# Kernel optimization log

Hardware: AMD Instinct MI355X
Metric: run time of the kernel (lower is better)

## Reference

```python
import jax, jax.numpy as jnp
from jax import lax
import numpy as np

D_MODEL = 1024
BATCH = 4
SEQ = 4096
DEPTH = 4
DEC_BATCH = 8
DEC_SEQ = 8192

N_EVEN = (DEPTH + 1) // 2
N_ODD = DEPTH // 2
NORM_EPS = 1e-6
CHUNK = 64
Q_BLOCK = 128

GLA_HEADS = 4
GLA_DK = D_MODEL // 8
GLA_DV = D_MODEL // 4
GLA_LR = 16
GLA_GATE_NORM = 16.0
GLA_K_TOT = GLA_HEADS * GLA_DK
GLA_V_TOT = GLA_HEADS * GLA_DV

POOL_GROUPS = 4
POOL_WINDOWS = (2, 4, 8, 16)
POOL_DG = D_MODEL // 8
POOL_W = POOL_GROUPS * POOL_DG

MLA_HEADS = 8
MLA_NOPE = D_MODEL // 16
MLA_ROPE = D_MODEL // 32
MLA_DV = D_MODEL // 16
MLA_Q_LORA = 3 * D_MODEL // 8
MLA_KV_LORA = D_MODEL // 4
MLA_W = MLA_HEADS * MLA_DV
ROPE_THETA = 10000.0

ML_HEADS = 4
ML_DH = D_MODEL // 8
ML_W = ML_HEADS * ML_DH

E_SPLITS = (GLA_K_TOT, GLA_K_TOT, GLA_V_TOT, GLA_V_TOT, 2 * GLA_LR, POOL_W, POOL_W)
E_COLS = sum(E_SPLITS)
E_OUT = GLA_V_TOT + POOL_W
O_SPLITS = (MLA_Q_LORA, MLA_KV_LORA, MLA_ROPE, MLA_W, ML_W, ML_W, ML_W, ML_W, 4 * ML_HEADS, ML_W)
O_COLS = sum(O_SPLITS)
O_OUT = MLA_W + ML_W


F32 = jnp.float32


def rmsnorm(x, g):
    xf = x.astype(F32)
    y = xf * lax.rsqrt(jnp.mean(xf * xf, axis=-1, keepdims=True) + NORM_EPS) * g.astype(F32)
    return y.astype(x.dtype)


def head_rmsnorm(o, g):
    y = o * lax.rsqrt(jnp.mean(o * o, axis=-1, keepdims=True) + NORM_EPS) * g.astype(F32)
    B, H, S, d = y.shape
    return y.transpose(0, 2, 1, 3).reshape(B, S, H * d)


def split_cols(z, sizes):
    idx = [int(i) for i in np.cumsum(sizes)[:-1]]
    return jnp.split(z, idx, axis=-1)


def to_heads(t, n_heads):
    B, S, _ = t.shape
    return t.reshape(B, S, n_heads, -1).transpose(0, 2, 1, 3)


def flip_seq(t):
    return jnp.flip(t, axis=2)


def chunk_first(t):
    B, H, S = t.shape[:3]
    t = t.reshape(B, H, S // CHUNK, CHUNK, *t.shape[3:])
    return jnp.moveaxis(t, 2, 0)


def chunk_last(t):
    t = jnp.moveaxis(t, 0, 2)
    B, H, N, L = t.shape[:4]
    return t.reshape(B, H, N * L, *t.shape[4:])


def gla_scan(q, k, v, log_a, inclusive):
    B, H, S, dk = q.shape
    dv = v.shape[-1]
    mask = jnp.tril(jnp.ones((CHUNK, CHUNK), bool), 0 if inclusive else -1)

    def step(state, inp):
        qc, kc, vc, ac = inp
        b = jnp.cumsum(ac, axis=-2)
        b_last = b[..., -1:, :]
        qe = qc * jnp.exp(b)
        a = jnp.einsum('bhid,bhjd->bhij', qe, kc * jnp.exp(-b))
        a = jnp.where(mask, a, 0.0)
        o = jnp.einsum('bhij,bhjv->bhiv', a, vc) + jnp.einsum('bhid,bhdv->bhiv', qe, state)
        state = (jnp.exp(b_last)[..., 0, :, None] * state
                 + jnp.einsum('bhjd,bhjv->bhdv', kc * jnp.exp(b_last - b), vc))
        return state, o

    init = jnp.zeros((B, H, dk, dv), F32)
    _, o = lax.scan(step, init, (chunk_first(q), chunk_first(k), chunk_first(v), chunk_first(log_a)))
    return chunk_last(o)


def mlstm_scan(q, k, v, log_i, log_f, inclusive):
    B, H, S, dk = q.shape
    dv = v.shape[-1]
    mask = jnp.tril(jnp.ones((CHUNK, CHUNK), bool), 0 if inclusive else -1)

    def step(carry, inp):
        C, n, m = carry
        qc, kc, vc, li, lf = inp
        b = jnp.cumsum(lf, axis=-1)
        g = b[..., -1]
        d = jnp.where(mask, b[..., :, None] - b[..., None, :] + li[..., None, :], -jnp.inf)
        inter = b + m[..., None]
        m_t = jnp.maximum(inter, jnp.max(d, axis=-1))
        s = jnp.einsum('bhid,bhjd->bhij', qc, kc) * jnp.exp(d - m_t[..., None])
        e = jnp.exp(inter - m_t)
        num = jnp.einsum('bhij,bhjv->bhiv', s, vc) + e[..., None] * jnp.einsum('bhid,bhdv->bhiv', qc, C)
        den = jnp.sum(s, axis=-1) + e * jnp.einsum('bhid,bhd->bhi', qc, n)
        h = num / jnp.maximum(jnp.abs(den), jnp.exp(-m_t))[..., None]
        lw = g[..., None] - b + li
        m_new = jnp.maximum(g + m, jnp.max(lw, axis=-1))
        wk = jnp.exp(lw - m_new[..., None])
        decay = jnp.exp(g + m - m_new)
        C = decay[..., None, None] * C + jnp.einsum('bhj,bhjd,bhjv->bhdv', wk, kc, vc)
        n = decay[..., None] * n + jnp.einsum('bhj,bhjd->bhd', wk, kc)
        return (C, n, m_new), h

    init = (jnp.zeros((B, H, dk, dv), F32), jnp.zeros((B, H, dk), F32), jnp.zeros((B, H), F32))
    _, h = lax.scan(step, init, (chunk_first(q), chunk_first(k), chunk_first(v),
                                 chunk_first(log_i), chunk_first(log_f)))
    return chunk_last(h)


def multiscale_pool(u, pool_w, pool_scale):
    B, S, _ = u.shape
    ug = u.astype(F32).reshape(B, S, POOL_GROUPS, POOL_DG)
    cs = jnp.concatenate([jnp.zeros_like(ug[:, :1]), jnp.cumsum(ug, axis=1)], axis=1)
    pos = jnp.arange(S)
    outs = []
    for gi, w in enumerate(POOL_WINDOWS):
        lo = jnp.clip(pos - w // 2, 0, S)
        hi = jnp.clip(pos + w // 2, 0, S)
        csg = cs[:, :, gi]
        win_sum = jnp.take(csg, hi, axis=1) - jnp.take(csg, lo, axis=1)
        cnt = (hi - lo).astype(F32)[None, :, None]
        outs.append(win_sum / cnt - ug[:, :, gi])
    pooled = jnp.stack(outs, axis=2)
    mixed = jnp.einsum('bsgc,gcd->bsgd', pooled, pool_w.astype(F32)).reshape(B, S, POOL_W)
    return mixed * pool_scale.astype(F32)


def rope_tables(S):
    inv = ROPE_THETA ** (-jnp.arange(0, MLA_ROPE, 2, dtype=F32) / MLA_ROPE)
    ang = jnp.arange(S, dtype=F32)[:, None] * inv[None, :]
    return jnp.cos(ang), jnp.sin(ang)


def apply_rope(x, cos, sin):
    xf = x.astype(F32)
    x1, x2 = jnp.split(xf, 2, axis=-1)
    return jnp.concatenate([x1 * cos - x2 * sin, x2 * cos + x1 * sin], axis=-1).astype(x.dtype)


def mla_attention(q_nope, q_rope, k_nope, k_rope, v):
    B, S, H, _ = q_nope.shape
    scale = (MLA_NOPE + MLA_ROPE) ** -0.5
    nb = S // Q_BLOCK

    def blocks(t):
        return jnp.moveaxis(t.reshape(B, nb, Q_BLOCK, *t.shape[2:]), 1, 0)

    def attend(qs):
        qn, qr = qs
        s = (jnp.einsum('bqhd,bkhd->bhqk', qn, k_nope, preferred_element_type=F32)
             + jnp.einsum('bqhr,bkr->bhqk', qr, k_rope, preferred_element_type=F32)) * scale
        p = jax.nn.softmax(s, axis=-1)
        return jnp.einsum('bhqk,bkhd->bqhd', p.astype(v.dtype), v)

    o = lax.map(attend, (blocks(q_nope), blocks(q_rope)))
    return jnp.moveaxis(o, 0, 1).reshape(B, S, H * MLA_DV)


def even_layer(h, w_in, a_up, a_bias, gla_norm_g, pool_w, pool_scale, w_out):
    B, S, _ = h.shape
    z = h @ w_in
    q, k, v, gla_gate, a_lr, pool_u, pool_gate = split_cols(z, E_SPLITS)
    q = to_heads(q, GLA_HEADS).astype(F32) * GLA_DK ** -0.5
    k = to_heads(k, GLA_HEADS).astype(F32)
    v = to_heads(v, GLA_HEADS).astype(F32)
    lr_f, lr_b = jnp.split(a_lr, 2, axis=-1)
    log_a_f = jax.nn.log_sigmoid((lr_f @ a_up[0] + a_bias[0]).astype(F32)) / GLA_GATE_NORM
    log_a_b = jax.nn.log_sigmoid((lr_b @ a_up[1] + a_bias[1]).astype(F32)) / GLA_GATE_NORM
    log_a_f = to_heads(log_a_f, GLA_HEADS)
    log_a_b = to_heads(log_a_b, GLA_HEADS)
    o = (gla_scan(q, k, v, log_a_f, True)
         + flip_seq(gla_scan(flip_seq(q), flip_seq(k), flip_seq(v), flip_seq(log_a_b), False)))
    gla_out = head_rmsnorm(o, gla_norm_g).astype(h.dtype) * jax.nn.silu(gla_gate)
    pool_out = multiscale_pool(pool_u, pool_w, pool_scale).astype(h.dtype) * jax.nn.silu(pool_gate)
    return jnp.concatenate([gla_out, pool_out], axis=-1) @ w_out


def odd_layer(h, cos, sin, w_in, q_norm_g, q_up, kv_norm_g, kv_up, if_bias, ml_norm_g, w_out):
    B, S, _ = h.shape
    z = h @ w_in
    cq, ckv, k_rope, mla_gate, mq, mk, mv, mo, mif, ml_gate = split_cols(z, O_SPLITS)
    qh = (rmsnorm(cq, q_norm_g) @ q_up).reshape(B, S, MLA_HEADS, MLA_NOPE + MLA_ROPE)
    q_nope, q_rope = qh[..., :MLA_NOPE], qh[..., MLA_NOPE:]
    kvh = (rmsnorm(ckv, kv_norm_g) @ kv_up).reshape(B, S, MLA_HEADS, MLA_NOPE + MLA_DV)
    k_nope, v_mla = kvh[..., :MLA_NOPE], kvh[..., MLA_NOPE:]
    q_rope = apply_rope(q_rope, cos[:, None, :], sin[:, None, :])
    k_rope = apply_rope(k_rope, cos, sin)
    mla_out = mla_attention(q_nope, q_rope, k_nope, k_rope, v_mla) * jax.nn.silu(mla_gate)
    q = to_heads(mq, ML_HEADS).astype(F32)
    k = to_heads(mk, ML_HEADS).astype(F32) * ML_DH ** -0.5
    v = to_heads(mv, ML_HEADS).astype(F32)
    gates = (mif.astype(F32) + if_bias.astype(F32)).reshape(B, S, 4, ML_HEADS).transpose(2, 0, 3, 1)
    li_f, li_b = gates[0], gates[1]
    lf_f, lf_b = jax.nn.log_sigmoid(gates[2]), jax.nn.log_sigmoid(gates[3])
    hm = (mlstm_scan(q, k, v, li_f, lf_f, True)
          + flip_seq(mlstm_scan(flip_seq(q), flip_seq(k), flip_seq(v), flip_seq(li_b), flip_seq(lf_b), False)))
    ml_out = head_rmsnorm(hm, ml_norm_g) * jax.nn.sigmoid(mo.astype(F32))
    ml_out = ml_out.astype(h.dtype) * jax.nn.silu(ml_gate)
    return jnp.concatenate([mla_out.astype(h.dtype), ml_out], axis=-1) @ w_out


def trunk(x, norm_g, final_norm_g, e_w_in, e_gla_a_up, e_gla_a_bias, e_gla_norm_g, e_pool_w,
          e_pool_scale, e_w_out, o_w_in, o_q_norm_g, o_q_up, o_kv_norm_g, o_kv_up, o_if_bias,
          o_mlstm_norm_g, o_w_out):
    S = x.shape[1]
    cos, sin = rope_tables(S)
    for layer in range(DEPTH):
        h = rmsnorm(x, norm_g[layer])
        i = layer // 2
        if layer % 2 == 0:
            y = even_layer(h, e_w_in[i], e_gla_a_up[i], e_gla_a_bias[i], e_gla_norm_g[i],
                           e_pool_w[i], e_pool_scale[i], e_w_out[i])
        else:
            y = odd_layer(h, cos, sin, o_w_in[i], o_q_norm_g[i], o_q_up[i], o_kv_norm_g[i], o_kv_up[i],
                          o_if_bias[i], o_mlstm_norm_g[i], o_w_out[i])
        x = x + y.astype(x.dtype)
    return rmsnorm(x, final_norm_g)


def setup_inputs(seed: int = 0) -> dict:
    key = jax.random.key(seed)
    ks = jax.random.split(key, 24)
# ... rest of the reference not shown
```

## Files before the change

kernel.hip:

```cpp
#include <hip/hip_runtime.h>
#include <hip/hip_cooperative_groups.h>
#include <cstdio>
namespace cg = cooperative_groups;

#ifndef SINGLE_LAUNCH
#define SINGLE_LAUNCH 1
#endif
#ifndef PHMASK
#define PHMASK 0xFFFF
#endif
#define PH_ON(b) ((PHMASK >> (b)) & 1)
#ifndef PROBE_GEMM
#define PROBE_GEMM 0
#endif
#ifndef PROBE_ATTN
#define PROBE_ATTN 0
#endif
#ifndef PROBE_CHAIN
#define PROBE_CHAIN 0
#endif
#ifndef PROBE_A
#define PROBE_A 0
#endif
#ifndef PROBE_B
// ... 13 lines not shown
constexpr int DM = 1024;
constexpr int NE = 4128, NE_PAD = 4352;
constexpr int NO = 4272, NO_PAD = 4352;
constexpr float EPS = 1e-6f;
constexpr int NPHASE = 26;
constexpr int LDS_BYTES = 72 * 1024;

struct Params {
  const float *x_prompt, *x_sample, *norm_g, *final_norm_g, *e_w_in, *e_a_up, *e_a_bias, *e_gla_norm_g,
      *e_pool_w, *e_pool_scale, *e_w_out, *o_w_in, *o_q_norm_g, *o_q_up, *o_kv_norm_g, *o_kv_up, *o_if_bias,
      *o_ml_norm_g, *o_w_out;
  float* out;
  bf16_t *WinE, *WinO, *WoutE, *WoutO, *QupT, *KVupT, *PoolWT, *AupT;
  int* counters;
  unsigned* bar;
  bf16_t *Qb, *Kt, *VtE, *Gb, *LRb, *PUb, *PGb, *TMP, *QEb, *KdTb;
  float* EB;
  bf16_t *CQb, *CKVb, *KRb, *MGb, *MQb, *MKb, *MKt, *MVt, *MOb, *MLGb, *NUMIf, *NUMIb, *Qa, *KNb, *VtA;
  float *MIF, *EBI, *WKg, *DENI, *DEC;
  int ph_lo, ph_hi;
};

typedef __bf16 hbf2 __attribute__((ext_vector_type(2)));
typedef float hf2 __attribute__((ext_vector_type(2)));
__device__ __forceinline__ bf16_t f2bf(float f) {
  __bf16 b = (__bf16)f;
  return __builtin_bit_cast(bf16_t, b);
}
__device__ __forceinline__ unsigned pk2bf(float a, float b) {
  hf2 v = {a, b};
// ... 133 lines not shown
    prep_weight(p.e_w_out + (long)l * 1536 * DM, 1536, DM, DM, nullptr, p.WoutE + (long)l * DM * 1536, gtid, gsize);
    prep_weight(p.o_w_out + (long)l * 1024 * DM, 1024, DM, DM, nullptr, p.WoutO + (long)l * DM * 1024, gtid, gsize);
    prep_weight(p.o_q_up + (long)l * 384 * 768, 384, 768, 768, p.o_q_norm_g + l * 384, p.QupT + (long)l * 768 * 384, gtid, gsize, 2);
    prep_weight(p.o_kv_up + (long)l * 256 * 1024, 256, 1024, 1024, p.o_kv_norm_g + l * 256, p.KVupT + (long)l * 1024 * 256, gtid, gsize, 3);
    for (int gi = 0; gi < 4; ++gi)
      prep_weight(p.e_pool_w + (long)(l * 4 + gi) * 128 * 128, 128, 128, 128, nullptr, p.PoolWT + (long)(l * 4 + gi) * 128 * 128, gtid, gsize);
    for (long idx = gtid; idx < 2 * 512 * 32; idx += gsize) {
      int r = (int)(idx & 31);
      int d = (int)((idx >> 5) & 511);
      int dir = (int)(idx >> 14);
      float v = (r < 16) ? p.e_a_up[((long)(l * 2 + dir) * 16 + r) * 512 + d] : 0.f;
      p.AupT[((long)(l * 2 + dir) * 512 + d) * 32 + r] = f2bf(v);
    }
  }
  if (gtid < 16) p.counters[gtid] = 0;
}

constexpr int G_LD = 40;
constexpr int G_BUF = (128 + 256) * G_LD;

template <int AMODE, int NI, class Epi>
__device__ void gemm_phase(int Mtiles, int Ntiles, int K, const bf16_t* __restrict__ Bt, const float* xa, const float* xb,
                           const bf16_t* A1, int ld1, int K1, const bf16_t* A2, int ld2, const Epi& epi, char* smem) {
  bf16_t* sbase = (bf16_t*)smem;
  float* sR = (float*)(smem + 70144);
  const int tid = otid(), lane = tid & 63, w = tid >> 6, c = lane & 15, g = lane >> 4;
  const int wm = w >> 1, wn = w & 1;
  const int nk = K / 32;
  const int xcd = blockIdx.x & 7, lb0 = blockIdx.x >> 3, nlb = gridDim.x >> 3;
  const int mper = Mtiles >> 3;
  for (int lt = lb0; lt < mper * Ntiles; lt += nlb) {
    const int mt = xcd * mper + lt / Ntiles, nt = lt % Ntiles;
    constexpr int BN = 32 * NI;
    const int m0 = mt * 128, n0 = nt * BN;
    f32x4 acc[4][NI];
#pragma unroll
    for (int i = 0; i < 4; ++i)
#pragma unroll
      for (int j = 0; j < NI; ++j) acc[i][j] = zero4();
    float ss[4] = {0.f, 0.f, 0.f, 0.f};
    f32x4 raf[4];
    bf16x8 rab[2];
    bf16x8 rb[NI / 2];
    const float* abase_f = (m0 < T_P) ? xa + (size_t)m0 * DM : xb + (size_t)(m0 - T_P) * DM;
    const unsigned aoff_f = (unsigned)(tid >> 3) * DM + 4 * (tid & 7);
    const unsigned boff = (unsigned)(tid >> 2) * K + 8 * (tid & 3);
    const bf16_t* bbase = Bt + (size_t)n0 * K;
#define GEMM_GLOAD(KT)                                                                              \
  {                                                                                                 \
    const int k0_ = (KT) * 32;                                                                      \
    if constexpr (AMODE == 0) {                                                                     \
      _Pragma("unroll") for (int i = 0; i < 4; ++i)                                                 \
        raf[i] = *(const f32x4*)(abase_f + k0_ + aoff_f + (unsigned)(32 * i) * DM);                 \
    } else {                                                                                        \
      const bf16_t* base_;                                                                          \
      int ld_;                                                                                      \
      if (k0_ < K1) { base_ = A1 + (size_t)m0 * ld1 + k0_; ld_ = ld1; }                             \
      else { base_ = A2 + (size_t)m0 * ld2 + (k0_ - K1); ld_ = ld2; }                               \
      _Pragma("unroll") for (int i = 0; i < 2; ++i)                                                 \
        rab[i] = *(const bf16x8*)(base_ + (unsigned)((tid >> 2) + 64 * i) * ld_ + 8 * (tid & 3));   \
    }                                                                                               \
    _Pragma("unroll") for (int i = 0; i < NI / 2; ++i)                                              \
      rb[i] = *(const bf16x8*)(bbase + k0_ + boff + (unsigned)(64 * i) * K);                        \
  }
#define GEMM_LSTORE(BUF)                                                                            \
  {                                                                                                 \
    bf16_t* sA_ = sbase + (BUF) * G_BUF;                                                            \
    bf16_t* sB_ = sA_ + 128 * G_LD;                                                                 \
    if constexpr (AMODE == 0) {                                                                     \
      _Pragma("unroll") for (int i = 0; i < 4; ++i) {                                               \
        f32x4 v = raf[i];                                                                           \
        ss[i] += v[0] * v[0] + v[1] * v[1] + v[2] * v[2] + v[3] * v[3];                             \
        uint2 o;                                                                                    \
        o.x = pk2bf(v[0], v[1]);                                                                    \
        o.y = pk2bf(v[2], v[3]);                                                                    \
        *(uint2*)(sA_ + ((tid >> 3) + 32 * i) * G_LD + 4 * (tid & 7)) = o;                          \
      }                                                                                             \
    } else {                                                                                        \
      _Pragma("unroll") for (int i = 0; i < 2; ++i) {                                               \
        bf16x8 v = rab[i];                                                                          \
        if constexpr (AMODE == 2) {                                                                 \
          _Pragma("unroll") for (int e = 0; e < 8; ++e) {                                           \
            float f = bf2f((bf16_t)v[e]);                                                           \
            ss[i] += f * f;                                                                         \
          }                                                                                         \
        }                                                                                           \
        *(bf16x8*)(sA_ + ((tid >> 2) + 64 * i) * G_LD + 8 * (tid & 3)) = v;                         \
      }                                                                                             \
    }                                                                                               \
    _Pragma("unroll") for (int i = 0; i < NI / 2; ++i)                                              \
      *(bf16x8*)(sB_ + ((tid >> 2) + 64 * i) * G_LD + 8 * (tid & 3)) = rb[i];                       \
  }
    __syncthreads();
    GEMM_GLOAD(0)
    GEMM_LSTORE(0)
    __syncthreads();
    for (int kt = 0; kt < nk; ++kt) {
      if (kt + 1 < nk) GEMM_GLOAD(kt + 1)
      {
        const bf16_t* sA_ = sbase + (kt & 1) * G_BUF;
        const bf16_t* sB_ = sA_ + 128 * G_LD;
        bf16x8 af[4];
#pragma unroll
        for (int mi = 0; mi < 4; ++mi) af[mi] = *(const bf16x8*)(sA_ + (wm * 64 + mi * 16 + c) * G_LD + g * 8);
#pragma unroll
        for (int ni = 0; ni < NI; ++ni) {
          bf16x8 bfr = *(const bf16x8*)(sB_ + (wn * (16 * NI) + ni * 16 + c) * G_LD + g * 8);
#pragma unroll
          for (int mi = 0; mi < 4; ++mi) acc[mi][ni] = mfma16(af[mi], bfr, acc[mi][ni]);
        }
      }
      if (kt + 1 < nk) GEMM_LSTORE((kt + 1) & 1)
      __syncthreads();
    }
    if constexpr (AMODE == 0) {
#pragma unroll
      for (int i = 0; i < 4; ++i) {
        float sv = ss[i];
        sv += sxor(sv, 1, lane); sv += sxor(sv, 2, lane); sv += sxor(sv, 4, lane);
        if ((tid & 7) == 0) sR[(tid >> 3) + 32 * i] = rsqrtf(sv / (float)K + EPS);
      }
      __syncthreads();
    } else if constexpr (AMODE == 2) {
#pragma unroll
      for (int i = 0; i < 2; ++i) {
        float sv = ss[i];
        sv += sxor(sv, 1, lane); sv += sxor(sv, 2, lane);
        if ((tid & 3) == 0) sR[(tid >> 2) + 64 * i] = rsqrtf(sv / (float)K + EPS);
      }
      __syncthreads();
    }
    if constexpr (Epi::staged) {
      bf16_t* sT = sbase;
      const float esc = epi.scale();
      const bool tr = epi.transposed(n0);
      if (tr) {
#pragma unroll
        for (int mi = 0; mi < 4; ++mi) {
// ... 34 lines not shown
        }
      } else {
#pragma unroll 4
        for (int i = 0; i < 2 * NI; ++i) {
          const int id = tid + 256 * i;
          const int row = id / (4 * NI), cc = id % (4 * NI);
          const bf16_t* sp = sT + row * (BN + 8) + 8 * cc;
          bf16x8 v = *(const bf16x8*)sp;
          epi.store_n(m0 + row, n0 + 8 * cc, v, sp);
        }
      }
    } else {
      epi(m0, n0, wm, wn, g, c, acc, sR);
    }
  }
#undef GEMM_GLOAD
#undef GEMM_LSTORE
}

__device__ __forceinline__ void rope_cs(int pos, int i, float& co, float& si) {
  float inv = exp2f(-(float)i * (13.287712379549449f / 16.f));
  float ang = (float)pos * inv;
  float n = rintf(ang * 0.15915494309189535f);
  float r = fmaf(-n, 6.28125f, ang);
  r = fmaf(-n, 0.0019353071795864769f, r);
  float rf = r * 0.15915494309189535f;
  si = __builtin_amdgcn_sinf(rf);
  co = __builtin_amdgcn_cosf(rf);
}

__device__ __forceinline__ void rope_chunk(int pos, int i0, bf16x8 x1, bf16x8 x2, bf16x8& o1, bf16x8& o2) {
#pragma unroll
// ... 96 lines not shown
struct EpiKVUp {
  static constexpr bool staged = true;
  bf16_t *KNb, *VtA;
  __device__ float scale() const { return 1.f; }
  __device__ bool transposed(int n0) const { return n0 >= 512; }
  template <int NI> __device__ void direct(int m0, int n0, int wm, int wn, int g, int c, f32x4 (&acc)[4][NI], const float* sR) const {}
  __device__ void store_t(int tok8, int col, bf16x8 v) const { *(bf16x8*)(VtA + (size_t)(col - 512) * T_TOK + tok8) = v; }
  __device__ void store_n(int tok, int col, bf16x8 v, const bf16_t* sp) const { *(bf16x8*)(KNb + (size_t)tok * 512 + col) = v; }
};

struct EpiOut {
  static constexpr bool staged = false;
  const float *xa, *xb;
  float* out;
  bool dry;
  __device__ void operator()(int m0, int n0, int wm, int wn, int g, int c, f32x4 (&acc)[4][8], const float* sR) const {
#pragma unroll
    for (int ni = 0; ni < 8; ++ni) {
      __builtin_amdgcn_sched_barrier(0);
      const int col = n0 + wn * 128 + ni * 16 + c;
#pragma unroll
      for (int mi = 0; mi < 4; ++mi) {
        const int tok = m0 + wm * 64 + mi * 16 + 4 * g;
#pragma unroll
        for (int j = 0; j < 4; ++j) {
          float xo = xrow(xa, xb, tok + j)[col];
          if (!dry) out[(long)(tok + j) * DM + col] = xo + acc[mi][ni][j];
        }
      }
    }
  }
};

__device__ __forceinline__ float scan16(float v, int c, int lane) {
  float t;
  t = bperm(lane - 1, v); if (c >= 1) v += t;
  t = bperm(lane - 2, v); if (c >= 2) v += t;
  t = bperm(lane - 4, v); if (c >= 4) v += t;
  t = bperm(lane - 8, v); if (c >= 8) v += t;
  return v;
}

__device__ __forceinline__ float logsig_fast(float x) { return fminf(x, 0.f) - __logf(1.f + __expf(-fabsf(x))); }
// ... 496 lines not shown
  }
}

#define ATTN_GLOAD(KT)                                                                              \
  {                                                                                                 \
    const long kb = tok0 + (KT) * 64;                                                               \
    rk0 = *(const bf16x8*)(p.KNb + (kb + (tid >> 3)) * 512 + head * 64 + 8 * (tid & 7));            \
    rk1 = *(const bf16x8*)(p.KNb + (kb + 32 + (tid >> 3)) * 512 + head * 64 + 8 * (tid & 7));       \
    rkr = *(const bf16x8*)(p.KRb + (kb + (tid >> 2)) * 32 + 8 * (tid & 3));                          \
    rv0 = *(const bf16x8*)(p.VtA + (long)(head * 64 + (tid >> 3)) * T_TOK + kb + 8 * (tid & 7));     \
    rv1 = *(const bf16x8*)(p.VtA + (long)(head * 64 + 32 + (tid >> 3)) * T_TOK + kb + 8 * (tid & 7)); \
  }
__device__ void attn_item(const Params& p, int item, char* smem, bool dry = false) {
  const int tid = otid(), lane = tid & 63, w = tid >> 6, c = lane & 15, g = lane >> 4;
  int s, head, qb;
  if (item < 4096) { s = 4 + item / 512; int rem = item % 512; head = rem / 64; qb = rem % 64; }
  else { int it = item - 4096; s = it / 256; int rem = it % 256; head = rem / 32; qb = rem % 32; }
  const int tok0 = s < 4 ? s * 4096 : T_P + (s - 4) * 8192;
  const int len = s < 4 ? 4096 : 8192;
  const int nkv = len / 64;
  bf16_t* sK = (bf16_t*)smem;
  bf16_t* sVt = sK + 64 * 104;
  const int qrow0 = tok0 + qb * 128 + 32 * w;
  bf16x8 qf[2][3];
#pragma unroll
  for (int nt = 0; nt < 2; ++nt)
#pragma unroll
    for (int ks = 0; ks < 3; ++ks)
      qf[nt][ks] = *(const bf16x8*)(p.Qa + (long)(qrow0 + 16 * nt + c) * 768 + head * 96 + 32 * ks + 8 * g);
  f32x4 ot[4][2];
#pragma unroll
  for (int vt = 0; vt < 4; ++vt) { ot[vt][0] = zero4(); ot[vt][1] = zero4(); }
  float mrun[2] = {-1e30f, -1e30f}, lrun[2] = {0.f, 0.f};
  bf16x8 rk0, rk1, rkr, rv0, rv1;
  ATTN_GLOAD(0)
  for (int kt = 0; kt < nkv; ++kt) {
    __syncthreads();
    *(bf16x8*)(sK + (tid >> 3) * 104 + 8 * (tid & 7)) = rk0;
    *(bf16x8*)(sK + (32 + (tid >> 3)) * 104 + 8 * (tid & 7)) = rk1;
    *(bf16x8*)(sK + (tid >> 2) * 104 + 64 + 8 * (tid & 3)) = rkr;
    *(bf16x8*)(sVt + (tid >> 3) * 72 + 8 * (tid & 7)) = rv0;
    *(bf16x8*)(sVt + (32 + (tid >> 3)) * 72 + 8 * (tid & 7)) = rv1;
    __syncthreads();
    if (kt + 1 < nkv) ATTN_GLOAD(kt + 1)
    f32x4 st[4][2];
#pragma unroll
    for (int k4 = 0; k4 < 4; ++k4) { st[k4][0] = zero4(); st[k4][1] = zero4(); }
#pragma unroll
    for (int ks = 0; ks < 3; ++ks)
#pragma unroll
      for (int k4 = 0; k4 < 4; ++k4) {
        bf16x8 kf = *(const bf16x8*)(sK + (16 * k4 + c) * 104 + 32 * ks + 8 * g);
        st[k4][0] = mfma16(kf, qf[0][ks], st[k4][0]);
        st[k4][1] = mfma16(kf, qf[1][ks], st[k4][1]);
      }
#pragma unroll
    for (int nt = 0; nt < 2; ++nt) {
      float mx = -1e30f;
#pragma unroll
      for (int k4 = 0; k4 < 4; ++k4)
#pragma unroll
        for (int j = 0; j < 4; ++j) mx = fmaxf(mx, st[k4][nt][j]);
      mx = fmaxf(mx, sxor(mx, 16, lane));
      mx = fmaxf(mx, sxor(mx, 32, lane));
      const float mn = fmaxf(mrun[nt], mx);
      const float alpha = __builtin_amdgcn_exp2f(mrun[nt] - mn);
      mrun[nt] = mn;
      float psum = 0.f;
#pragma unroll
      for (int k4 = 0; k4 < 4; ++k4)
#pragma unroll
        for (int j = 0; j < 4; ++j) {
          float pv = __builtin_amdgcn_exp2f(st[k4][nt][j] - mn);
          st[k4][nt][j] = pv;
          psum += pv;
        }
      lrun[nt] = lrun[nt] * alpha + psum;
#pragma unroll
      for (int vt = 0; vt < 4; ++vt) ot[vt][nt] = ot[vt][nt] * alpha;
    }
#pragma unroll
    for (int k2 = 0; k2 < 2; ++k2) {
      bf16x8 pb[2];
#pragma unroll
      for (int nt = 0; nt < 2; ++nt) {
        typedef __attribute__((ext_vector_type(4))) unsigned u32x4;
        u32x4 pk;
        pk[0] = pk2bf(st[2 * k2][nt][0], st[2 * k2][nt][1]);
        pk[1] = pk2bf(st[2 * k2][nt][2], st[2 * k2][nt][3]);
        pk[2] = pk2bf(st[2 * k2 + 1][nt][0], st[2 * k2 + 1][nt][1]);
        pk[3] = pk2bf(st[2 * k2 + 1][nt][2], st[2 * k2 + 1][nt][3]);
        pb[nt] = __builtin_bit_cast(bf16x8, pk);
      }
#pragma unroll
      for (int vt = 0; vt < 4; ++vt) {
        us4 lo = *(const us4*)(sVt + (16 * vt + c) * 72 + 32 * k2 + 4 * g);
        us4 hi = *(const us4*)(sVt + (16 * vt + c) * 72 + 32 * k2 + 16 + 4 * g);
        bf16x8 av;
#pragma unroll
        for (int e = 0; e < 4; ++e) { av[e] = (short)lo[e]; av[4 + e] = (short)hi[e]; }
        ot[vt][0] = mfma16(av, pb[0], ot[vt][0]);
        ot[vt][1] = mfma16(av, pb[1], ot[vt][1]);
      }
    }
  }
#pragma unroll
  for (int nt = 0; nt < 2; ++nt) {
    float lt = lrun[nt];
    lt += sxor(lt, 16, lane);
    lt += sxor(lt, 32, lane);
    const float inv = 1.f / lt;
    const long tok = qrow0 + 16 * nt + c;
#pragma unroll
    for (int vt = 0; vt < 4; ++vt) {
      bf16_t* gp = p.MGb + tok * 512 + head * 64 + 16 * vt + 4 * g;
      us4 gt = *(const us4*)gp;
      us4 o;
#pragma unroll
      for (int j = 0; j < 4; ++j) o[j] = f2bf(ot[vt][nt][j] * inv * siluf_(bf2f(gt[j])));
      if (!dry) *(us4*)gp = o;
    }
  }
// ... 76 lines not shown
  }
}

__device__ void run_phase(const Params& p, int ph, char* smem) {
  if (ph == 0) { if (PH_ON(0)) phase_prep(p); return; }
  if (ph == NPHASE - 1) { if (PROBE_B) phase_final(p, true); if (PH_ON(11)) phase_final(p); return; }
  const int q = ph - 1;
  const int layer = (q < 5) ? 0 : (q < 12) ? 1 : (q < 17) ? 2 : 3;
  const int sub = (q < 5) ? q : (q < 12) ? q - 5 : (q < 17) ? q - 12 : q - 17;
  const int li = layer >> 1;
  const float* xa = (layer == 0) ? p.x_prompt : p.out;
  const float* xb = (layer == 0) ? p.x_sample : p.out + (long)T_P * DM;
  if ((layer & 1) == 0) {
    if (sub == 0) {
      EpiEvenIn e{p.Qb, p.Kt, p.VtE, p.Gb, p.LRb, p.PUb, p.PGb};
      for (int rep = 0; rep < 1 + PROBE_GEMM; ++rep)
      if (PH_ON(1)) gemm_phase<0, 8>(T_TOK / 128, NE_PAD / 256, DM, p.WinE + (long)li * NE_PAD * DM, xa, xb, nullptr, 0, 0, nullptr, 0, e, smem);
    } else if (sub == 1) {
#if PROBE_A
      for (int item = blockIdx.x; item < 5120; item += gridDim.x) gla_intra_item(p, li, item, smem, true);
#endif
#if PROBE_B
      for (int item = blockIdx.x; item < 5120; item += gridDim.x) pool_item(p, li, item, smem, true);
#endif
      for (int item = blockIdx.x; item < 5120 + 5120; item += gridDim.x) {
        if (item < 5120) { if (PH_ON(2)) gla_intra_item(p, li, item, smem); }
        else { if (PH_ON(3)) pool_item(p, li, item - 5120, smem); }
      }
    } else if (sub == 2) {
      for (int rep = PROBE_CHAIN ? 0 : 1; rep < 2; ++rep)
      for (int item = blockIdx.x; item < 384; item += gridDim.x)
        if (PH_ON(2)) gla_chain_item(p, li, item, smem, rep == 0);
    } else if (sub == 3) {
      if (PROBE_B) phase_gla_combine(p, li, true);
      if (PH_ON(4)) phase_gla_combine(p, li);
    } else {
      if (PROBE_GEMM) { EpiOut ed{xa, xb, p.out, true}; gemm_phase<1, 8>(T_TOK / 128, DM / 256, 1536, p.WoutE + (long)li * DM * 1536, nullptr, nullptr, p.Gb, 1024, 1024, p.PGb, 512, ed, smem); }
      EpiOut e{xa, xb, p.out, false};
      if (PH_ON(5)) gemm_phase<1, 8>(T_TOK / 128, DM / 256, 1536, p.WoutE + (long)li * DM * 1536, nullptr, nullptr, p.Gb, 1024, 1024, p.PGb, 512, e, smem);
    }
  } else {
    if (sub == 0) {
      EpiOddIn e{p.CQb, p.CKVb, p.KRb, p.MGb, p.MQb, p.MKb, p.MKt, p.MVt, p.MOb, p.MLGb, p.MIF};
      for (int rep = 0; rep < 1 + PROBE_GEMM; ++rep)
      if (PH_ON(6)) gemm_phase<0, 8>(T_TOK / 128, NO_PAD / 256, DM, p.WinO + (long)li * NO_PAD * DM, xa, xb, nullptr, 0, 0, nullptr, 0, e, smem);
    } else if (sub == 1) {
      for (int rep = 0; rep < 1 + PROBE_A; ++rep)
      for (int item = blockIdx.x; item < 5120; item += gridDim.x)
        if (PH_ON(8)) ml_intra_item(p, li, item, smem);
    } else if (sub == 2) {
      for (int rep = PROBE_MLCHAIN ? 0 : 1; rep < 2; ++rep)
      for (int item = blockIdx.x; item < 384; item += gridDim.x)
        if (PH_ON(8)) ml_chain_item(p, li, item, smem, rep == 0);
    } else if (sub == 3) {
      if (PROBE_B) phase_ml_combine(p, li, true);
      if (PH_ON(10)) phase_ml_combine(p, li);
    } else if (sub == 4) {
      EpiQUp eq{p.Qa};
      if (PH_ON(7)) gemm_phase<2, 4>(T_TOK / 128, 768 / 128, 384, p.QupT + (long)li * 768 * 384, nullptr, nullptr, p.CQb, 384, 384, p.CQb, 384, eq, smem);
      EpiKVUp ek{p.KNb, p.VtA};
      if (PH_ON(7)) gemm_phase<2, 4>(T_TOK / 128, 1024 / 128, 256, p.KVupT + (long)li * 1024 * 256, nullptr, nullptr, p.CKVb, 256, 256, p.CKVb, 256, ek, smem);
    } else if (sub == 5) {
      __shared__ int s_item;
      for (;;) {
        __syncthreads();
        if (threadIdx.x == 0) s_item = atomicAdd(p.counters + li, 1);
        __syncthreads();
        const int item = s_item;
        if (item >= 5120) break;
        if (PH_ON(9)) attn_item(p, item, smem);
      }
    } else {
      EpiOut e{xa, xb, p.out, false};
      if (PH_ON(5)) gemm_phase<1, 8>(T_TOK / 128, DM / 256, 1024, p.WoutO + (long)li * DM * 1024, nullptr, nullptr, p.MGb, 512, 512, p.MLGb, 512, e, smem);
    }
  }
}

__global__ void __launch_bounds__(256, 2) mega_kernel(Params p) {
  extern __shared__ __attribute__((aligned(16))) char smem[];
  cg::grid_group grid = cg::this_grid();
  __shared__ uint4 xb_words;
  if (threadIdx.x == 0) xb_words = make_uint4(0u, 0u, 0u, 0u);
  __syncthreads();
  XcdBarrier xb = xcd_barrier_post(p.bar, (volatile LAS unsigned*)&xb_words);
  for (int ph = p.ph_lo; ph < p.ph_hi; ++ph) {
    if (ph > p.ph_lo) {
      if (ph == p.ph_lo + 1) grid.sync();
// ... 22 lines not shown
  for (int i = 0; i < 19; ++i) pin[i] = (const float*)d_in[i];
  p.out = (float*)d_out;
  char* ws = (char*)d_ws;
  size_t off = 0;
  auto take = [&](size_t bytes) { char* r = ws + off; off += (bytes + 255) & ~(size_t)255; return r; };
  p.WinE = (bf16_t*)take((size_t)2 * NE_PAD * DM * 2);
  p.WinO = (bf16_t*)take((size_t)2 * NO_PAD * DM * 2);
  p.WoutE = (bf16_t*)take((size_t)2 * DM * 1536 * 2);
  p.WoutO = (bf16_t*)take((size_t)2 * DM * 1024 * 2);
  p.QupT = (bf16_t*)take((size_t)2 * 768 * 384 * 2);
  p.KVupT = (bf16_t*)take((size_t)2 * 1024 * 256 * 2);
  p.PoolWT = (bf16_t*)take((size_t)2 * 4 * 128 * 128 * 2);
  p.AupT = (bf16_t*)take((size_t)2 * 2 * 512 * 32 * 2);
  p.counters = (int*)take(256);
  p.bar = (unsigned*)take((size_t)XCD_BAR_WORDS * 4);
  const size_t act0 = off;
  const size_t T = T_TOK;
  p.Qb = (bf16_t*)take(T * 512 * 2);
  p.Kt = (bf16_t*)take(T * 512 * 2);
  p.QEb = (bf16_t*)take(T * 512 * 2);
  p.KdTb = (bf16_t*)take(T * 512 * 2);
  p.EB = (float*)take((size_t)2 * 1280 * 512 * 4);
  p.VtE = (bf16_t*)take(T * 1024 * 2);
  p.Gb = (bf16_t*)take(T * 1024 * 2);
  p.LRb = (bf16_t*)take(T * 32 * 2);
  p.PUb = (bf16_t*)take(T * 512 * 2);
  p.PGb = (bf16_t*)take(T * 512 * 2);
  p.TMP = (bf16_t*)take(T * 1024 * 2);
  const size_t even_end = off;
  off = act0;
  p.MGb = (bf16_t*)take(T * 512 * 2);
  p.MLGb = (bf16_t*)take(T * 512 * 2);
  p.CQb = (bf16_t*)take(T * 384 * 2);
  p.CKVb = (bf16_t*)take(T * 256 * 2);
  p.KRb = (bf16_t*)take(T * 32 * 2);
  const size_t r2 = off;
  p.MQb = (bf16_t*)take(T * 512 * 2);
  p.MKb = (bf16_t*)take(T * 512 * 2);
  p.MKt = (bf16_t*)take(T * 512 * 2);
  p.MVt = (bf16_t*)take(T * 512 * 2);
  p.MOb = (bf16_t*)take(T * 512 * 2);
  p.NUMIf = (bf16_t*)take(T * 512 * 2);
// ... 34 lines not shown
```

Baseline: 17.53 ms.

## Precompute bf16 residual and row sum-of-squares; double-buffer GEMM regs; widen attention tiles

```diff
diff --git a/kernel.hip b/kernel.hip
--- a/kernel.hip
+++ b/kernel.hip
@@ -51,6 +51,7 @@
   bf16_t *WinE, *WinO, *WoutE, *WoutO, *QupT, *KVupT, *PoolWT, *AupT;
   int* counters;
   unsigned* bar;
+  float* SSQ;
   bf16_t *Qb, *Kt, *VtE, *Gb, *LRb, *PUb, *PGb, *TMP, *QEb, *KdTb;
   float* EB;
   bf16_t *CQb, *CKVb, *KRb, *MGb, *MQb, *MKb, *MKt, *MVt, *MOb, *MLGb, *NUMIf, *NUMIb, *Qa, *KNb, *VtA;
@@ -214,13 +215,37 @@
     }
   }
   if (gtid < 16) p.counters[gtid] = 0;
+  {
+    const int tid_ = otid();
+    const int lane = tid_ & 63, w = tid_ >> 6;
+    for (int tok = blockIdx.x * 4 + w; tok < T_TOK; tok += gridDim.x * 4) {
+      const float* xp = xrow(p.x_prompt, p.x_sample, tok) + 16 * lane;
+      float ssv = 0.f;
+      unsigned pk[8];
+#pragma unroll
+      for (int i = 0; i < 4; ++i) {
+        const f32x4 v = *(const f32x4*)(xp + 4 * i);
+        ssv += v[0] * v[0] + v[1] * v[1] + v[2] * v[2] + v[3] * v[3];
+        pk[2 * i] = pk2bf(v[0], v[1]);
+        pk[2 * i + 1] = pk2bf(v[2], v[3]);
+      }
+      uint4 o0, o1;
+      o0.x = pk[0]; o0.y = pk[1]; o0.z = pk[2]; o0.w = pk[3];
+      o1.x = pk[4]; o1.y = pk[5]; o1.z = pk[6]; o1.w = pk[7];
+      *(uint4*)(p.TMP + (size_t)tok * DM + 16 * lane) = o0;
+      *(uint4*)(p.TMP + (size_t)tok * DM + 16 * lane + 8) = o1;
+#pragma unroll
+      for (int d = 1; d < 64; d <<= 1) ssv += sxor(ssv, d, lane);
+      if (lane < 8) p.SSQ[(size_t)tok * 8 + lane] = (lane == 0) ? ssv : 0.f;
+    }
+  }
 }
 
 constexpr int G_LD = 40;
 constexpr int G_BUF = (128 + 256) * G_LD;
 
 template <int AMODE, int NI, class Epi>
-__device__ void gemm_phase(int Mtiles, int Ntiles, int K, const bf16_t* __restrict__ Bt, const float* xa, const float* xb,
+__device__ __forceinline__ void gemm_phase(int Mtiles, int Ntiles, int K, const bf16_t* __restrict__ Bt, const float* ssq, const float* unused_,
                            const bf16_t* A1, int ld1, int K1, const bf16_t* A2, int ld2, const Epi& epi, char* smem) {
   bf16_t* sbase = (bf16_t*)smem;
   float* sR = (float*)(smem + 70144);
@@ -238,90 +263,78 @@
     for (int i = 0; i < 4; ++i)
 #pragma unroll
       for (int j = 0; j < NI; ++j) acc[i][j] = zero4();
-    float ss[4] = {0.f, 0.f, 0.f, 0.f};
-    f32x4 raf[4];
-    bf16x8 rab[2];
-    bf16x8 rb[NI / 2];
-    const float* abase_f = (m0 < T_P) ? xa + (size_t)m0 * DM : xb + (size_t)(m0 - T_P) * DM;
-    const unsigned aoff_f = (unsigned)(tid >> 3) * DM + 4 * (tid & 7);
+    float ss[2] = {0.f, 0.f};
+    bf16x8 ra0[2], ra1[2];
+    bf16x8 rb0[NI / 2], rb1[NI / 2];
     const unsigned boff = (unsigned)(tid >> 2) * K + 8 * (tid & 3);
     const bf16_t* bbase = Bt + (size_t)n0 * K;
-#define GEMM_GLOAD(KT)                                                                              \
+#define G_LOAD(RA, RB, KT)                                                                          \
   {                                                                                                 \
     const int k0_ = (KT) * 32;                                                                      \
-    if constexpr (AMODE == 0) {                                                                     \
-      _Pragma("unroll") for (int i = 0; i < 4; ++i)                                                 \
-        raf[i] = *(const f32x4*)(abase_f + k0_ + aoff_f + (unsigned)(32 * i) * DM);                 \
-    } else {                                                                                        \
-      const bf16_t* base_;                                                                          \
-      int ld_;                                                                                      \
-      if (k0_ < K1) { base_ = A1 + (size_t)m0 * ld1 + k0_; ld_ = ld1; }                             \
-      else { base_ = A2 + (size_t)m0 * ld2 + (k0_ - K1); ld_ = ld2; }                               \
-      _Pragma("unroll") for (int i = 0; i < 2; ++i)                                                 \
-        rab[i] = *(const bf16x8*)(base_ + (unsigned)((tid >> 2) + 64 * i) * ld_ + 8 * (tid & 3));   \
-    }                                                                                               \
+    const bf16_t* base_;                                                                            \
+    int ld_;                                                                                        \
+    if (k0_ < K1) { base_ = A1 + (size_t)m0 * ld1 + k0_; ld_ = ld1; }                               \
+    else { base_ = A2 + (size_t)m0 * ld2 + (k0_ - K1); ld_ = ld2; }                                 \
+    _Pragma("unroll") for (int i = 0; i < 2; ++i)                                                   \
+      RA[i] = *(const bf16x8*)(base_ + (unsigned)((tid >> 2) + 64 * i) * ld_ + 8 * (tid & 3));      \
     _Pragma("unroll") for (int i = 0; i < NI / 2; ++i)                                              \
-      rb[i] = *(const bf16x8*)(bbase + k0_ + boff + (unsigned)(64 * i) * K);                        \
-  }
-#define GEMM_LSTORE(BUF)                                                                            \
+      RB[i] = *(const bf16x8*)(bbase + k0_ + boff + (unsigned)(64 * i) * K);                        \
+  }
+#define G_STORE(RA, RB, BUF)                                                                        \
   {                                                                                                 \
     bf16_t* sA_ = sbase + (BUF) * G_BUF;                                                            \
     bf16_t* sB_ = sA_ + 128 * G_LD;                                                                 \
-    if constexpr (AMODE == 0) {                                                                     \
-      _Pragma("unroll") for (int i = 0; i < 4; ++i) {                                               \
-        f32x4 v = raf[i];                                                                           \
-        ss[i] += v[0] * v[0] + v[1] * v[1] + v[2] * v[2] + v[3] * v[3];                             \
-        uint2 o;                                                                                    \
-        o.x = pk2bf(v[0], v[1]);                                                                    \
-        o.y = pk2bf(v[2], v[3]);                                                                    \
-        *(uint2*)(sA_ + ((tid >> 3) + 32 * i) * G_LD + 4 * (tid & 7)) = o;                          \
+    _Pragma("unroll") for (int i = 0; i < 2; ++i) {                                                 \
+      bf16x8 v = RA[i];                                                                             \
+      if constexpr (AMODE == 2) {                                                                   \
+        _Pragma("unroll") for (int e = 0; e < 8; ++e) {                                             \
+          float f = bf2f((bf16_t)v[e]);                                                             \
+          ss[i] += f * f;                                                                           \
+        }                                                                                           \
       }                                                                                             \
-    } else {                                                                                        \
-      _Pragma("unroll") for (int i = 0; i < 2; ++i) {                                               \
-        bf16x8 v = rab[i];                                                                          \
-        if constexpr (AMODE == 2) {                                                                 \
-          _Pragma("unroll") for (int e = 0; e < 8; ++e) {                                           \
-            float f = bf2f((bf16_t)v[e]);                                                           \
-            ss[i] += f * f;                                                                         \
-          }                                                                                         \
-        }                                                                                           \
-        *(bf16x8*)(sA_ + ((tid >> 2) + 64 * i) * G_LD + 8 * (tid & 3)) = v;                         \
-      }                                                                                             \
+      *(bf16x8*)(sA_ + ((tid >> 2) + 64 * i) * G_LD + 8 * (tid & 3)) = v;                           \
     }                                                                                               \
     _Pragma("unroll") for (int i = 0; i < NI / 2; ++i)                                              \
-      *(bf16x8*)(sB_ + ((tid >> 2) + 64 * i) * G_LD + 8 * (tid & 3)) = rb[i];                       \
+      *(bf16x8*)(sB_ + ((tid >> 2) + 64 * i) * G_LD + 8 * (tid & 3)) = RB[i];                       \
+  }
+#define G_COMPUTE(BUF)                                                                              \
+  {                                                                                                 \
+    const bf16_t* sA_ = sbase + (BUF) * G_BUF;                                                      \
+    const bf16_t* sB_ = sA_ + 128 * G_LD;                                                           \
+    bf16x8 af[4];                                                                                   \
+    _Pragma("unroll") for (int mi = 0; mi < 4; ++mi)                                                \
+      af[mi] = *(const bf16x8*)(sA_ + (wm * 64 + mi * 16 + c) * G_LD + g * 8);                      \
+    _Pragma("unroll") for (int ni = 0; ni < NI; ++ni) {                                             \
+      bf16x8 bfr = *(const bf16x8*)(sB_ + (wn * (16 * NI) + ni * 16 + c) * G_LD + g * 8);           \
+      _Pragma("unroll") for (int mi = 0; mi < 4; ++mi) acc[mi][ni] = mfma16(af[mi], bfr, acc[mi][ni]); \
+    }                                                                                               \
   }
     __syncthreads();
-    GEMM_GLOAD(0)
-    GEMM_LSTORE(0)
+    if constexpr (AMODE == 3) {
+      if (tid < 128) {
+        const f32x4 p0 = *(const f32x4*)(ssq + (size_t)(m0 + tid) * 8);
+        const f32x4 p1 = *(const f32x4*)(ssq + (size_t)(m0 + tid) * 8 + 4);
+        const float sv = (p0[0] + p0[1]) + (p0[2] + p0[3]) + (p1[0] + p1[1]) + (p1[2] + p1[3]);
+        sR[tid] = rsqrtf(sv * (1.f / 1024.f) + EPS);
+      }
+    }
+    G_LOAD(ra0, rb0, 0)
+    if (nk > 1) G_LOAD(ra1, rb1, 1)
+    G_STORE(ra0, rb0, 0)
     __syncthreads();
-    for (int kt = 0; kt < nk; ++kt) {
-      if (kt + 1 < nk) GEMM_GLOAD(kt + 1)
-      {
-        const bf16_t* sA_ = sbase + (kt & 1) * G_BUF;
-        const bf16_t* sB_ = sA_ + 128 * G_LD;
-        bf16x8 af[4];
-#pragma unroll
-        for (int mi = 0; mi < 4; ++mi) af[mi] = *(const bf16x8*)(sA_ + (wm * 64 + mi * 16 + c) * G_LD + g * 8);
-#pragma unroll
-        for (int ni = 0; ni < NI; ++ni) {
-          bf16x8 bfr = *(const bf16x8*)(sB_ + (wn * (16 * NI) + ni * 16 + c) * G_LD + g * 8);
-#pragma unroll
-          for (int mi = 0; mi < 4; ++mi) acc[mi][ni] = mfma16(af[mi], bfr, acc[mi][ni]);
-        }
-      }
-      if (kt + 1 < nk) GEMM_LSTORE((kt + 1) & 1)
+    for (int kt = 0; kt < nk; kt += 2) {
+      if (kt + 2 < nk) G_LOAD(ra0, rb0, kt + 2)
+      G_COMPUTE(0)
+      if (kt + 1 < nk) G_STORE(ra1, rb1, 1)
       __syncthreads();
-    }
-    if constexpr (AMODE == 0) {
-#pragma unroll
-      for (int i = 0; i < 4; ++i) {
-        float sv = ss[i];
-        sv += sxor(sv, 1, lane); sv += sxor(sv, 2, lane); sv += sxor(sv, 4, lane);
-        if ((tid & 7) == 0) sR[(tid >> 3) + 32 * i] = rsqrtf(sv / (float)K + EPS);
-      }
-      __syncthreads();
-    } else if constexpr (AMODE == 2) {
+      if (kt + 1 < nk) {
+        if (kt + 3 < nk) G_LOAD(ra1, rb1, kt + 3)
+        G_COMPUTE(1)
+        if (kt + 2 < nk) G_STORE(ra0, rb0, 0)
+        __syncthreads();
+      }
+    }
+    if constexpr (AMODE == 2) {
 #pragma unroll
       for (int i = 0; i < 2; ++i) {
         float sv = ss[i];
@@ -386,8 +399,9 @@
       epi(m0, n0, wm, wn, g, c, acc, sR);
     }
   }
-#undef GEMM_GLOAD
-#undef GEMM_LSTORE
+#undef G_LOAD
+#undef G_STORE
+#undef G_COMPUTE
 }
 
 __device__ __forceinline__ void rope_cs(int pos, int i, float& co, float& si) {
@@ -514,19 +528,34 @@
   const float *xa, *xb;
   float* out;
   bool dry;
+  bf16_t* hb;
+  float* ssq;
   __device__ void operator()(int m0, int n0, int wm, int wn, int g, int c, f32x4 (&acc)[4][8], const float* sR) const {
-#pragma unroll
-    for (int ni = 0; ni < 8; ++ni) {
+    const int lane = g * 16 + c;
+#pragma unroll
+    for (int mi = 0; mi < 4; ++mi) {
+      const int tok = m0 + wm * 64 + mi * 16 + 4 * g;
+      float rs[4] = {0.f, 0.f, 0.f, 0.f};
+#pragma unroll
+      for (int ni = 0; ni < 8; ++ni) {
+        __builtin_amdgcn_sched_barrier(0);
+        const int col = n0 + wn * 128 + ni * 16 + c;
+#pragma unroll
+        for (int j = 0; j < 4; ++j) {
+          const float xn = xrow(xa, xb, tok + j)[col] + acc[mi][ni][j];
+          rs[j] += xn * xn;
+          if (!dry) {
+            out[(long)(tok + j) * DM + col] = xn;
+            if (hb) hb[(long)(tok + j) * DM + col] = f2bf(xn);
+          }
+        }
+      }
       __builtin_amdgcn_sched_barrier(0);
-      const int col = n0 + wn * 128 + ni * 16 + c;
-#pragma unroll
-      for (int mi = 0; mi < 4; ++mi) {
-        const int tok = m0 + wm * 64 + mi * 16 + 4 * g;
-#pragma unroll
-        for (int j = 0; j < 4; ++j) {
-          float xo = xrow(xa, xb, tok + j)[col];
-          if (!dry) out[(long)(tok + j) * DM + col] = xo + acc[mi][ni][j];
-        }
+#pragma unroll
+      for (int j = 0; j < 4; ++j) {
+        float v = rs[j];
+        v += sxor(v, 1, lane); v += sxor(v, 2, lane); v += sxor(v, 4, lane); v += sxor(v, 8, lane);
+        if (c == 0 && !dry) ssq[(size_t)(tok + j) * 8 + (n0 >> 8) * 2 + wn] = v;
       }
     }
   }
@@ -1053,24 +1082,30 @@
 __device__ void attn_item(const Params& p, int item, char* smem, bool dry = false) {
   const int tid = otid(), lane = tid & 63, w = tid >> 6, c = lane & 15, g = lane >> 4;
   int s, head, qb;
-  if (item < 4096) { s = 4 + item / 512; int rem = item % 512; head = rem / 64; qb = rem % 64; }
-  else { int it = item - 4096; s = it / 256; int rem = it % 256; head = rem / 32; qb = rem % 32; }
+  if (item < 2048) { s = 4 + item / 256; int rem = item % 256; head = rem / 32; qb = rem % 32; }
+  else { int it = item - 2048; s = it / 128; int rem = it % 128; head = rem / 16; qb = rem % 16; }
   const int tok0 = s < 4 ? s * 4096 : T_P + (s - 4) * 8192;
   const int len = s < 4 ? 4096 : 8192;
   const int nkv = len / 64;
   bf16_t* sK = (bf16_t*)smem;
   bf16_t* sVt = sK + 64 * 104;
-  const int qrow0 = tok0 + qb * 128 + 32 * w;
-  bf16x8 qf[2][3];
-#pragma unroll
-  for (int nt = 0; nt < 2; ++nt)
-#pragma unroll
-    for (int ks = 0; ks < 3; ++ks)
+  const int qrow0 = tok0 + qb * 256 + 64 * w;
+  bf16_t* sQr = sVt + 64 * 72;
+  bf16x8 qf[4][2];
+#pragma unroll
+  for (int nt = 0; nt < 4; ++nt) {
+#pragma unroll
+    for (int ks = 0; ks < 2; ++ks)
       qf[nt][ks] = *(const bf16x8*)(p.Qa + (long)(qrow0 + 16 * nt + c) * 768 + head * 96 + 32 * ks + 8 * g);
-  f32x4 ot[4][2];
-#pragma unroll
-  for (int vt = 0; vt < 4; ++vt) { ot[vt][0] = zero4(); ot[vt][1] = zero4(); }
-  float mrun[2] = {-1e30f, -1e30f}, lrun[2] = {0.f, 0.f};
+    bf16x8 qr = *(const bf16x8*)(p.Qa + (long)(qrow0 + 16 * nt + c) * 768 + head * 96 + 64 + 8 * g);
+    *(bf16x8*)(sQr + ((w * 4 + nt) * 64 + lane) * 8) = qr;
+  }
+  f32x4 ot[4][4];
+#pragma unroll
+  for (int vt = 0; vt < 4; ++vt)
+#pragma unroll
+    for (int nt = 0; nt < 4; ++nt) ot[vt][nt] = zero4();
+  float mrun[4] = {-1e30f, -1e30f, -1e30f, -1e30f}, lrun[4] = {0.f, 0.f, 0.f, 0.f};
   bf16x8 rk0, rk1, rkr, rv0, rv1;
   ATTN_GLOAD(0)
   for (int kt = 0; kt < nkv; ++kt) {
@@ -1082,69 +1117,80 @@
     *(bf16x8*)(sVt + (32 + (tid >> 3)) * 72 + 8 * (tid & 7)) = rv1;
     __syncthreads();
     if (kt + 1 < nkv) ATTN_GLOAD(kt + 1)
-    f32x4 st[4][2];
-#pragma unroll
-    for (int k4 = 0; k4 < 4; ++k4) { st[k4][0] = zero4(); st[k4][1] = zero4(); }
-#pragma unroll
-    for (int ks = 0; ks < 3; ++ks)
-#pragma unroll
-      for (int k4 = 0; k4 < 4; ++k4) {
-        bf16x8 kf = *(const bf16x8*)(sK + (16 * k4 + c) * 104 + 32 * ks + 8 * g);
-        st[k4][0] = mfma16(kf, qf[0][ks], st[k4][0]);
-        st[k4][1] = mfma16(kf, qf[1][ks], st[k4][1]);
-      }
-#pragma unroll
-    for (int nt = 0; nt < 2; ++nt) {
-      float mx = -1e30f;
-#pragma unroll
-      for (int k4 = 0; k4 < 4; ++k4)
-#pragma unroll
-        for (int j = 0; j < 4; ++j) mx = fmaxf(mx, st[k4][nt][j]);
-      mx = fmaxf(mx, sxor(mx, 16, lane));
-      mx = fmaxf(mx, sxor(mx, 32, lane));
-      const float mn = fmaxf(mrun[nt], mx);
-      const float alpha = __builtin_amdgcn_exp2f(mrun[nt] - mn);
-      mrun[nt] = mn;
-      float psum = 0.f;
-#pragma unroll
-      for (int k4 = 0; k4 < 4; ++k4)
-#pragma unroll
-        for (int j = 0; j < 4; ++j) {
-          float pv = __builtin_amdgcn_exp2f(st[k4][nt][j] - mn);
-          st[k4][nt][j] = pv;
-          psum += pv;
+#pragma unroll 1
+    for (int half = 0; half < 2; ++half) {
+      f32x4 st[2][4];
+#pragma unroll
+      for (int k4 = 0; k4 < 2; ++k4)
+#pragma unroll
+        for (int nt = 0; nt < 4; ++nt) st[k4][nt] = zero4();
+#pragma unroll
+      for (int ks = 0; ks < 2; ++ks)
+#pragma unroll
+        for (int k4 = 0; k4 < 2; ++k4) {
+          bf16x8 kf = *(const bf16x8*)(sK + (32 * half + 16 * k4 + c) * 104 + 32 * ks + 8 * g);
+#pragma unroll
+          for (int nt = 0; nt < 4; ++nt) st[k4][nt] = mfma16(kf, qf[nt][ks], st[k4][nt]);
         }
-      lrun[nt] = lrun[nt] * alpha + psum;
-#pragma unroll
-      for (int vt = 0; vt < 4; ++vt) ot[vt][nt] = ot[vt][nt] * alpha;
-    }
-#pragma unroll
-    for (int k2 = 0; k2 < 2; ++k2) {
-      bf16x8 pb[2];
-#pragma unroll
-      for (int nt = 0; nt < 2; ++nt) {
+      {
+        bf16x8 kr0 = *(const bf16x8*)(sK + (32 * half + c) * 104 + 64 + 8 * g);
+        bf16x8 kr1 = *(const bf16x8*)(sK + (32 * half + 16 + c) * 104 + 64 + 8 * g);
+#pragma unroll
+        for (int nt = 0; nt < 4; ++nt) {
+          bf16x8 qr = *(const bf16x8*)(sQr + ((w * 4 + nt) * 64 + lane) * 8);
+          st[0][nt] = mfma16(kr0, qr, st[0][nt]);
+          st[1][nt] = mfma16(kr1, qr, st[1][nt]);
+        }
+      }
+      __builtin_amdgcn_sched_barrier(0);
+      bf16x8 pb[4];
+#pragma unroll
+      for (int nt = 0; nt < 4; ++nt) {
+        float mx = -1e30f;
+#pragma unroll
+        for (int k4 = 0; k4 < 2; ++k4)
+#pragma unroll
+          for (int j = 0; j < 4; ++j) mx = fmaxf(mx, st[k4][nt][j]);
+        mx = fmaxf(mx, sxor(mx, 16, lane));
+        mx = fmaxf(mx, sxor(mx, 32, lane));
+        const float mn = fmaxf(mrun[nt], mx);
+        const float alpha = __builtin_amdgcn_exp2f(mrun[nt] - mn);
+        mrun[nt] = mn;
+        float psum = 0.f;
+#pragma unroll
+        for (int k4 = 0; k4 < 2; ++k4)
+#pragma unroll
+          for (int j = 0; j < 4; ++j) {
+            float pv = __builtin_amdgcn_exp2f(st[k4][nt][j] - mn);
+            st[k4][nt][j] = pv;
+            psum += pv;
+          }
+        lrun[nt] = lrun[nt] * alpha + psum;
+#pragma unroll
+        for (int vt = 0; vt < 4; ++vt) ot[vt][nt] = ot[vt][nt] * alpha;
         typedef __attribute__((ext_vector_type(4))) unsigned u32x4;
         u32x4 pk;
-        pk[0] = pk2bf(st[2 * k2][nt][0], st[2 * k2][nt][1]);
-        pk[1] = pk2bf(st[2 * k2][nt][2], st[2 * k2][nt][3]);
-        pk[2] = pk2bf(st[2 * k2 + 1][nt][0], st[2 * k2 + 1][nt][1]);
-        pk[3] = pk2bf(st[2 * k2 + 1][nt][2], st[2 * k2 + 1][nt][3]);
+        pk[0] = pk2bf(st[0][nt][0], st[0][nt][1]);
+        pk[1] = pk2bf(st[0][nt][2], st[0][nt][3]);
+        pk[2] = pk2bf(st[1][nt][0], st[1][nt][1]);
+        pk[3] = pk2bf(st[1][nt][2], st[1][nt][3]);
         pb[nt] = __builtin_bit_cast(bf16x8, pk);
       }
+      __builtin_amdgcn_sched_barrier(0);
 #pragma unroll
       for (int vt = 0; vt < 4; ++vt) {
-        us4 lo = *(const us4*)(sVt + (16 * vt + c) * 72 + 32 * k2 + 4 * g);
-        us4 hi = *(const us4*)(sVt + (16 * vt + c) * 72 + 32 * k2 + 16 + 4 * g);
+        us4 lo = *(const us4*)(sVt + (16 * vt + c) * 72 + 32 * half + 4 * g);
+        us4 hi = *(const us4*)(sVt + (16 * vt + c) * 72 + 32 * half + 16 + 4 * g);
         bf16x8 av;
 #pragma unroll
         for (int e = 0; e < 4; ++e) { av[e] = (short)lo[e]; av[4 + e] = (short)hi[e]; }
-        ot[vt][0] = mfma16(av, pb[0], ot[vt][0]);
-        ot[vt][1] = mfma16(av, pb[1], ot[vt][1]);
-      }
-    }
-  }
-#pragma unroll
-  for (int nt = 0; nt < 2; ++nt) {
+#pragma unroll
+        for (int nt = 0; nt < 4; ++nt) ot[vt][nt] = mfma16(av, pb[nt], ot[vt][nt]);
+      }
+    }
+  }
+#pragma unroll
+  for (int nt = 0; nt < 4; ++nt) {
     float lt = lrun[nt];
     lt += sxor(lt, 16, lane);
     lt += sxor(lt, 32, lane);
@@ -1251,8 +1297,7 @@
   if ((layer & 1) == 0) {
     if (sub == 0) {
       EpiEvenIn e{p.Qb, p.Kt, p.VtE, p.Gb, p.LRb, p.PUb, p.PGb};
-      for (int rep = 0; rep < 1 + PROBE_GEMM; ++rep)
-      if (PH_ON(1)) gemm_phase<0, 8>(T_TOK / 128, NE_PAD / 256, DM, p.WinE + (long)li * NE_PAD * DM, xa, xb, nullptr, 0, 0, nullptr, 0, e, smem);
+      if (PH_ON(1)) gemm_phase<3, 8>(T_TOK / 128, NE_PAD / 256, DM, p.WinE + (long)li * NE_PAD * DM, p.SSQ, nullptr, p.TMP, DM, DM, p.TMP, DM, e, smem);
     } else if (sub == 1) {
 #if PROBE_A
       for (int item = blockIdx.x; item < 5120; item += gridDim.x) gla_intra_item(p, li, item, smem, true);
@@ -1272,15 +1317,13 @@
       if (PROBE_B) phase_gla_combine(p, li, true);
       if (PH_ON(4)) phase_gla_combine(p, li);
     } else {
-      if (PROBE_GEMM) { EpiOut ed{xa, xb, p.out, true}; gemm_phase<1, 8>(T_TOK / 128, DM / 256, 1536, p.WoutE + (long)li * DM * 1536, nullptr, nullptr, p.Gb, 1024, 1024, p.PGb, 512, ed, smem); }
-      EpiOut e{xa, xb, p.out, false};
+      EpiOut e{xa, xb, p.out, false, p.NUMIf, p.SSQ};
       if (PH_ON(5)) gemm_phase<1, 8>(T_TOK / 128, DM / 256, 1536, p.WoutE + (long)li * DM * 1536, nullptr, nullptr, p.Gb, 1024, 1024, p.PGb, 512, e, smem);
     }
   } else {
     if (sub == 0) {
       EpiOddIn e{p.CQb, p.CKVb, p.KRb, p.MGb, p.MQb, p.MKb, p.MKt, p.MVt, p.MOb, p.MLGb, p.MIF};
-      for (int rep = 0; rep < 1 + PROBE_GEMM; ++rep)
-      if (PH_ON(6)) gemm_phase<0, 8>(T_TOK / 128, NO_PAD / 256, DM, p.WinO + (long)li * NO_PAD * DM, xa, xb, nullptr, 0, 0, nullptr, 0, e, smem);
+      if (PH_ON(6)) gemm_phase<3, 8>(T_TOK / 128, NO_PAD / 256, DM, p.WinO + (long)li * NO_PAD * DM, p.SSQ, nullptr, p.NUMIf, DM, DM, p.NUMIf, DM, e, smem);
     } else if (sub == 1) {
       for (int rep = 0; rep < 1 + PROBE_A; ++rep)
       for (int item = blockIdx.x; item < 5120; item += gridDim.x)
@@ -1304,11 +1347,11 @@
         if (threadIdx.x == 0) s_item = atomicAdd(p.counters + li, 1);
         __syncthreads();
         const int item = s_item;
-        if (item >= 5120) break;
+        if (item >= 2560) break;
         if (PH_ON(9)) attn_item(p, item, smem);
       }
     } else {
-      EpiOut e{xa, xb, p.out, false};
+      EpiOut e{xa, xb, p.out, false, (layer == 3) ? nullptr : p.TMP, p.SSQ};
       if (PH_ON(5)) gemm_phase<1, 8>(T_TOK / 128, DM / 256, 1024, p.WoutO + (long)li * DM * 1024, nullptr, nullptr, p.MGb, 512, 512, p.MLGb, 512, e, smem);
     }
   }
@@ -1361,18 +1404,19 @@
   p.AupT = (bf16_t*)take((size_t)2 * 2 * 512 * 32 * 2);
   p.counters = (int*)take(256);
   p.bar = (unsigned*)take((size_t)XCD_BAR_WORDS * 4);
+  p.SSQ = (float*)take((size_t)T_TOK * 8 * 4);
   const size_t act0 = off;
   const size_t T = T_TOK;
+  p.Gb = (bf16_t*)take(T * 1024 * 2);
+  p.PGb = (bf16_t*)take(T * 512 * 2);
   p.Qb = (bf16_t*)take(T * 512 * 2);
   p.Kt = (bf16_t*)take(T * 512 * 2);
   p.QEb = (bf16_t*)take(T * 512 * 2);
   p.KdTb = (bf16_t*)take(T * 512 * 2);
   p.EB = (float*)take((size_t)2 * 1280 * 512 * 4);
   p.VtE = (bf16_t*)take(T * 1024 * 2);
-  p.Gb = (bf16_t*)take(T * 1024 * 2);
   p.LRb = (bf16_t*)take(T * 32 * 2);
   p.PUb = (bf16_t*)take(T * 512 * 2);
-  p.PGb = (bf16_t*)take(T * 512 * 2);
   p.TMP = (bf16_t*)take(T * 1024 * 2);
   const size_t even_end = off;
   off = act0;
```

After: 17.24 ms. No clear change (-1.6%).
